# Kernel tuning notes

Hardware: AMD Instinct MI355X
Metric: run time of the kernel (lower is better)

The kernel has to match this reference:

```python
import jax
import jax.numpy as jnp
from jax import lax
import numpy as np


D_MODEL = 1024
BATCH = 32
SEQ = 2048
DEPTH = 1

D_MIX = D_MODEL
D_ATTN = D_MIX // 2
D_HGRN = D_MIX - D_ATTN
ATTN_HEAD_DIM = 64
N_ATTN_HEADS = D_ATTN // ATTN_HEAD_DIM
HGRN_EXPAND = 128
N_HGRN_HEADS = D_HGRN // HGRN_EXPAND
HGRN_VDIM = D_HGRN // N_HGRN_HEADS
D_FF = 128 * ((8 * D_MODEL // 3 + 127) // 128)
N_MOD = 9
Q_BLOCK = 128
HGRN_CHUNK = 64
FFN_RES = 0.5
EPS = 1e-6
IN_SIZES = (D_ATTN, D_ATTN, D_ATTN, N_ATTN_HEADS, D_HGRN, D_HGRN, D_HGRN, D_HGRN)


def _rms(x, g):
    xf = x.astype(jnp.float32)
    y = xf * lax.rsqrt(jnp.mean(xf * xf, axis=-1, keepdims=True) + EPS)
    return (y * g.astype(jnp.float32)).astype(x.dtype)


def _modulate(x, g, shift, scale):
    return _rms(x, g) * (1 + scale[:, None, :]) + shift[:, None, :]


def _swiglu(h, w_in, w_out):
    gate, up = jnp.split(h @ w_in, 2, axis=-1)
    return (jax.nn.silu(gate) * up) @ w_out


def _forgetting_attention(q, k, v, fg_logit, q_g, k_g):
    B, S, H, Dh = q.shape
    q = _rms(q, q_g).transpose(0, 2, 1, 3)
    k = _rms(k, k_g).transpose(0, 2, 1, 3)
    v = v.transpose(0, 2, 1, 3)
    logf = jax.nn.log_sigmoid(fg_logit.astype(jnp.float32))
    F = jnp.cumsum(logf, axis=1).transpose(0, 2, 1)
    scale = Dh ** -0.5
    outs = []
    for blk in range(S // Q_BLOCK):
        q0 = blk * Q_BLOCK
        L = q0 + Q_BLOCK
        s = jnp.einsum('bhqd,bhkd->bhqk', q[:, :, q0:L], k[:, :, :L],
                       preferred_element_type=jnp.float32) * scale
        s = s + F[:, :, q0:L, None] - F[:, :, None, :L]
        qpos = q0 + jnp.arange(Q_BLOCK)
        kpos = jnp.arange(L)
        s = jnp.where(kpos[None, :] <= qpos[:, None], s, -jnp.inf)
        p = jax.nn.softmax(s, axis=-1)
        outs.append(jnp.einsum('bhqk,bhkd->bhqd', p.astype(v.dtype), v[:, :, :L]))
    o = jnp.concatenate(outs, axis=2)
    return o.transpose(0, 2, 1, 3).reshape(B, S, H * Dh)


def _hgrn2(q, f_logit, i, lb):
    B, S, H, K = q.shape
    V = i.shape[-1]
    z = f_logit.astype(jnp.float32)
    lbf = lb.astype(jnp.float32).reshape(H, K)
    logf = jnp.logaddexp(jnp.log(lbf), jnp.log1p(-lbf) + jax.nn.log_sigmoid(z))
    kk = (1 - lbf) * jax.nn.sigmoid(-z)
    qf = jax.nn.silu(q.astype(jnp.float32))
    C = HGRN_CHUNK
    NC = S // C

    def to_chunks(t):
        return t.reshape(B, NC, C, H, t.shape[-1]).transpose(1, 0, 3, 2, 4)

    xs = (to_chunks(qf), to_chunks(kk), to_chunks(i.astype(jnp.float32)), to_chunks(logf))
    causal = jnp.tril(jnp.ones((C, C), dtype=bool))

    def step(state, inp):
        qb, kb, vb, gb = inp
        b = jnp.cumsum(gb, axis=2)
        o_inter = jnp.einsum('bhck,bhkv->bhcv', qb * jnp.exp(b), state)
        diff = b[:, :, :, None, :] - b[:, :, None, :, :]
        decay = jnp.exp(jnp.where(causal[:, :, None], diff, -jnp.inf))
        A = jnp.einsum('bhtk,bhsk,bhtsk->bhts', qb, kb, decay)
        o_intra = jnp.einsum('bhts,bhsv->bhtv', A, vb)
        b_last = b[:, :, -1:, :]
        new_state = (jnp.exp(b_last[:, :, 0, :])[..., None] * state
                     + jnp.einsum('bhsk,bhsv->bhkv', kb * jnp.exp(b_last - b), vb))
        return new_state, o_inter + o_intra

    s0 = jnp.zeros((B, H, K, V), jnp.float32)
    _, o = lax.scan(step, s0, xs)
    return o.transpose(1, 0, 3, 2, 4).reshape(B, S, H, V).astype(q.dtype)


def _hybrid_mixer(h, w_in, b_fgate, q_g, k_g, attn_out_g, lb, hgrn_out_g, w_out):
    B, S, _ = h.shape
    proj = h @ w_in
    idx = np.cumsum(IN_SIZES)[:-1].tolist()
    qa, ka, va, fg, qh, fh, ih, gh = jnp.split(proj, idx, axis=-1)
    heads_a = lambda t: t.reshape(B, S, N_ATTN_HEADS, ATTN_HEAD_DIM)
    o_a = _forgetting_attention(heads_a(qa), heads_a(ka), heads_a(va), fg + b_fgate, q_g, k_g)
    o_a = _rms(o_a, attn_out_g)
    heads_k = lambda t: t.reshape(B, S, N_HGRN_HEADS, HGRN_EXPAND)
    o_h = _hgrn2(heads_k(qh), heads_k(fh), ih.reshape(B, S, N_HGRN_HEADS, HGRN_VDIM), lb)
    o_h = _rms(o_h, hgrn_out_g.reshape(N_HGRN_HEADS, HGRN_VDIM)).reshape(B, S, D_HGRN)
    o_h = o_h * jax.nn.silu(gh)
    return jnp.concatenate([o_a, o_h], axis=-1) @ w_out


def setup_inputs(seed: int = 0) -> dict:
    key = jax.random.key(seed)
    ks = jax.random.split(key, 24)
    f32 = jnp.float32
    nrm = lambda k, shape, s: s * jax.random.normal(k, shape, f32)
    L = DEPTH
    w_in_mix = jnp.concatenate([
        nrm(ks[9], (L, D_MODEL, 3 * D_ATTN), D_MODEL ** -0.5),
        nrm(ks[10], (L, D_MODEL, N_ATTN_HEADS), 0.1 * D_MODEL ** -0.5),
        nrm(ks[11], (L, D_MODEL, 4 * D_HGRN), D_MODEL ** -0.5)], axis=-1)
    return {
        'x': nrm(ks[0], (BATCH, SEQ, D_MODEL), 1.0),
        'c': nrm(ks[1], (BATCH, D_MODEL), 1.0),
        'w_ada': nrm(ks[2], (L, D_MODEL, N_MOD * D_MODEL), 0.5 * D_MODEL ** -0.5),
        'b_ada': nrm(ks[3], (L, N_MOD * D_MODEL), 0.02),
        'g_norm1': 1 + nrm(ks[4], (L, D_MODEL), 0.02),
        'ffn1_w_in': nrm(ks[5], (L, D_MODEL, 2 * D_FF), D_MODEL ** -0.5),
        'ffn1_w_out': nrm(ks[6], (L, D_FF, D_MODEL), D_FF ** -0.5),
        'g_norm_mix': 1 + nrm(ks[7], (L, D_MODEL), 0.02),
        'w_in_mix': w_in_mix,
        'b_fgate': jax.random.uniform(ks[12], (L, N_ATTN_HEADS), f32, 1.0, 4.0),
        'q_norm_g': 1 + nrm(ks[13], (L, ATTN_HEAD_DIM), 0.02),
        'k_norm_g': 1 + nrm(ks[14], (L, ATTN_HEAD_DIM), 0.02),
        'attn_out_g': 1 + nrm(ks[15], (L, D_ATTN), 0.02),
        'hgrn_lb_logits': nrm(ks[16], (DEPTH + 1, D_HGRN), 0.1),
        'hgrn_out_g': 1 + nrm(ks[17], (L, D_HGRN), 0.02),
        'w_out_mix': nrm(ks[18], (L, D_MIX, D_MODEL), D_MIX ** -0.5),
        'g_norm2': 1 + nrm(ks[19], (L, D_MODEL), 0.02),
        'ffn2_w_in': nrm(ks[20], (L, D_MODEL, 2 * D_FF), D_MODEL ** -0.5),
        'ffn2_w_out': nrm(ks[21], (L, D_FF, D_MODEL), D_FF ** -0.5),
    }


def reference(x, c, w_ada, b_ada, g_norm1, ffn1_w_in, ffn1_w_out, g_norm_mix, w_in_mix,
              b_fgate, q_norm_g, k_norm_g, attn_out_g, hgrn_lb_logits, hgrn_out_g,
              w_out_mix, g_norm2, ffn2_w_in, ffn2_w_out):
    lb_all = jnp.cumsum(jax.nn.softmax(hgrn_lb_logits.astype(jnp.float32), axis=0), axis=0)
    cs = jax.nn.silu(c)
    for l in range(DEPTH):
        mod = cs @ w_ada[l] + b_ada[l]
        sh1, sc1, gt1, shm, scm, gtm, sh2, sc2, gt2 = jnp.split(mod, N_MOD, axis=-1)
        h = _modulate(x, g_norm1[l], sh1, sc1)
        x = x + FFN_RES * gt1[:, None, :] * _swiglu(h, ffn1_w_in[l], ffn1_w_out[l])
        h = _modulate(x, g_norm_mix[l], shm, scm)
        x = x + gtm[:, None, :] * _hybrid_mixer(h, w_in_mix[l], b_fgate[l], q_norm_g[l], k_norm_g[l],
                                                attn_out_g[l], lb_all[l], hgrn_out_g[l], w_out_mix[l])
        h = _modulate(x, g_norm2[l], sh2, sc2)
        x = x + FFN_RES * gt2[:, None, :] * _swiglu(h, ffn2_w_in[l], ffn2_w_out[l])
    return x
```

## Files before the change

### kernel.hip

```cpp
#include <hip/hip_runtime.h>
#include <hip/hip_cooperative_groups.h>
#include <cstdio>
#include <cstdint>
namespace cg = cooperative_groups;
namespace pg8 {
#define PG8_LAS __attribute__((address_space(3)))
typedef unsigned short bf16_t;
typedef short bf16x8 __attribute__((ext_vector_type(8)));
typedef float f32x4 __attribute__((ext_vector_type(4)));
typedef unsigned u32x4 __attribute__((ext_vector_type(4)));
constexpr int BM = 256, BK = 64, HALF = 128, HTB = HALF * BK * 2  , STAGE_BYTES = 8 * HTB, NXCD = 8, WGM = 8;

__host__ __device__ __forceinline__ int lds_byte(int r, int c) { const int st = (r >> 4) * 2 + (c >> 5), rr = r & 15, cc = c & 31, ob = rr * 64 + cc * 2; return st * 1024 + (ob ^ (((ob >> 9) & 1) << 5)); }
__host__ __device__ __forceinline__ void stage_rc(int b, int& R, int& C) { const int st = b / 1024, sb = b % 1024, swz = sb ^ (((sb >> 9) & 1) << 5); R = (st >> 1) * 16 + swz / 64; C = (st & 1) * 32 + (swz % 64) / 2; }
__host__ __device__ __forceinline__ int perm32(int rho) { const int n = rho >> 4, i = rho & 15; return 8 * (i >> 2) + 4 * n + (i & 3); }

struct Unit { int pm, pn; };
struct Gemm { const bf16_t* A; const bf16_t* Bt; int M, N, K; };

struct StaticOrder {
    int nM, nN, nwg, G, c;
    __host__ __device__ void init(int M, int N, int G_, int c_) { nM = M / BM; nN = N / BM; nwg = nM * nN; G = G_; c = c_; }
    __host__ __device__ bool next(int i, Unit& u) const {
        const long L = (long)i * G + c; if (L >= nwg) return false;
// ... 313 lines not shown

#ifndef ATTN_STORE16
#define ATTN_STORE16(p,v) (*(u32x4*)(p)=(v))
#endif
template<int THRL> __device__ __forceinline__ void attn_unit(int b,int h,int qb,const bf16*Q,const bf16*__restrict__ K,const bf16*__restrict__ V,bf16*O,const float*__restrict__ Fg,float*__restrict__ ssq,char*shm){
  int tid_=threadIdx.x; asm volatile("":"+v"(tid_)); const int tid=tid_,lane=tid&63,r32=lane&31,hi=lane>>5; const int wid=__builtin_amdgcn_readfirstlane(tid>>6);
  const long rowbase=(long)b*SEQ; const int q0=qb*QB;
  const bf16*Qw=Q+(rowbase+q0+wid*QBLK)*DM+h*D;
  const bf16*Kh=K+rowbase*DM+h*D,*Vh=V+rowbase*DM+h*D;
  const lds_cptr shm3=(lds_cptr)shm;
  const unsigned lds0=(unsigned)(uintptr_t)shm;
  float*wsf=(float*)(shm+LDS_WS)+wid*64;
  const bf16*ksrc=Kh+(long)lane*DM+wid*8;
  const bf16*vsrc=Vh+(long)(16*(wid&3)+(lane>>2))*DM+(wid>>2)*32+(lane&3)*8;
  const unsigned kdst=lds0+LDS_K+wid*1024, vdst=lds0+LDS_V+wid*1024;
  #define DMA_K(t,slot) glds16(ksrc+(long)(t)*KVBLK*DM,(unsigned)__builtin_amdgcn_readfirstlane(kdst+(slot)))
  #define DMA_V(t,slot) glds16(vsrc+(long)(t)*KVBLK*DM,(unsigned)__builtin_amdgcn_readfirstlane(vdst+(slot)))
  const int vb0=(int)(lds0+LDS_V)+((lane>>4)&1)*32+(lane&3)*8+(4*hi+((lane&15)>>2))*64;
  const char*Kbase=shm+LDS_K; bf16x8 kf[8];
  const lds_cptr kp0=shm3+LDS_K+hi*1024+r32*16; const lds_cptr vp0=shm3+LDS_V+((lane>>4)&1)*32+(lane&3)*8+(4*hi+((lane&15)>>2))*64;
  const int NT=(q0+QB)/KVBLK;
  typedef __attribute__((address_space(3))) float lds_f; typedef float f32x4_t __attribute__((ext_vector_type(4)));
  lds_f*const ftab=(lds_f*)(shm3+LDS_FT);
  if(tid*4<q0+QB){ const f32x4_t fv_=*reinterpret_cast<const f32x4_t*>(Fg+tid*4); *(__attribute__((address_space(3))) f32x4_t*)(ftab+tid*4)=fv_; }
  DMA_K(0,0);DMA_V(0,0);DMA_K(1,SLOTB);
  bf16x8 qr[4];
  #pragma unroll
  for(int d0=0;d0<4;++d0)qr[d0]=*reinterpret_cast<const bf16x8*>(&Qw[(long)r32*DM+d0*16+hi*8]);
  float mhat=0.f,l_reg=0.f;f32x16 o[2];o[0]=f32x16{};o[1]=f32x16{};const f32x16 negm=f32x16{}; float negs=Fg[q0+wid*QBLK+r32];
  const int qrel=wid*QBLK+r32;
  #define CMASK(P0,P1,t) do{int jb_=(t)-(NT-4); if(jb_>=0)cmask(P0,P1,jb_,qrel,hi);}while(0)
  #define KBIAS(P0,P1,t) do{ const lds_f*ft_=ftab+64*(t)+4*hi; \
    _Pragma("unroll") for(int g_=0;g_<4;++g_){ { const f32x4_t a_=*(const __attribute__((address_space(3))) f32x4_t*)(ft_+8*g_); \
      _Pragma("unroll") for(int e_=0;e_<4;++e_){P0[4*g_+e_]+=(negs-a_[e_]);} } SBAR(); { const f32x4_t b_=*(const __attribute__((address_space(3))) f32x4_t*)(ft_+32+8*g_); \
      _Pragma("unroll") for(int e_=0;e_<4;++e_){P1[4*g_+e_]+=(negs-b_[e_]);} } SBAR(); } }while(0)
  bool resc=false;
  #define START(P0,P1) do{ const float rm=rowmax(P0,P1); resc=false; \
    { const float dl=rm; mhat=fadd_s(mhat,dl); \
      _Pragma("unroll") for(int r=0;r<16;++r){P0[r]=fsub_s(P0[r],dl);P1[r]=fsub_s(P1[r],dl);} \
      negs-=dl; } \
    _Pragma("unroll") for(int r=0;r<16;++r)P0[r]=__builtin_amdgcn_exp2f(P0[r]); }while(0)
  #define RESC() do{ if(resc){ asm volatile("s_waitcnt lgkmcnt(0)":::"memory"); \
      _Pragma("unroll") for(int d_=0;d_<2;++d_) _Pragma("unroll") for(int r=0;r<16;++r)o[d_][r]*=wsf[crow(r,hi)]; } }while(0)
  f32x16 pA0,pA1,pB0,pB1;
  int sl_prev=0,sl_cur=0,sl_next=SLOTB;
  #define ROT() do{sl_prev=sl_cur;sl_cur=sl_next;sl_next=(sl_next==(NSLOT-1)*SLOTB)?0:sl_next+SLOTB;}while(0)
  DMA_K(2,2*SLOTB);
  WAIT_BAR(3);
  qkt(pA0,pA1,Kbase,qr,negm,r32,hi);asm volatile("s_nop 15\n\ts_nop 7":"+v"(pA0),"+v"(pA1));KBIAS(pA0,pA1,0);CMASK(pA0,pA1,0);
  START(pA0,pA1);
  _Pragma("unroll") for(int r=0;r<16;++r)pA1[r]=__builtin_amdgcn_exp2f(pA1[r]);
  WAIT_BAR(0);
  DMA_K(3,0);DMA_V(1,SLOTB);
  ROT();
  kload8(kf,kp0+sl_cur);
  WAIT_BAR(2);
  s16x4 vlo[8],vhi[8]; u32x4 pw0,pw1,pw2,pw3;
  #define PKW(P,B) cvtpk_s(P[B],P[B+1])
  #define PAF(k) __builtin_bit_cast(bf16x8,pw##k)
  #define VFR(i) (bf16x8){vlo[i][0],vlo[i][1],vlo[i][2],vlo[i][3],vhi[i][0],vhi[i][1],vhi[i][2],vhi[i][3]}
  #define PIN(x) asm volatile("":"+v"(x))
  #define MX3(a,b,c) __builtin_fmaxf(__builtin_fmaxf((a),(b)),(c))
  #define GAPA(MF,A0,A1,A2,A3,W0,W1,PW) do{ MF; sacc+=A0; sacc+=A1; sacc+=A2; sacc+=A3; PIN(sacc); W0; W1; PIN(PW); SBAR(); }while(0)
  #define EX(v) __builtin_amdgcn_exp2f(v)
  #define GAPB(MF,X,B) do{ MF; X[B]=EX(X[B]); X[B+1]=EX(X[B+1]); X[B+2]=EX(X[B+2]); X[B+3]=EX(X[B+3]); PIN(X); SBAR(); }while(0)
  #define VRD(i) do{ vlo[i]=vtr(vp_+(((i)>>2)*4096+((i)&3)*1024)); vhi[i]=vtr(vp_+(((i)>>2)*4096+((i)&3)*1024+512)); }while(0)
  #define KRD(G,j) do{ if(G){ kload2(kf,kp0+sl_next,j); SBAR(); } }while(0)
  #define STEP(C0,C1,P0,P1,t,GK,GV,GL) do{ SBAR(); \
// ... 75 lines not shown
      float s2=0.f; _Pragma("unroll") for(int e=0;e<4;++e){ const float lo_=__uint_as_float(v[e]<<16), hi_=__uint_as_float(v[e]&0xffff0000u); s2+=lo_*lo_+hi_*hi_; }
      s2+=__shfl_xor(s2,1); s2+=__shfl_xor(s2,2); s2+=__shfl_xor(s2,4); if(ch==0)sq[(long)row*NHEAD]=s2; } }
  asm volatile("s_waitcnt lgkmcnt(0)\n\ts_barrier":::"memory");
  #undef DMA_K
  #undef KBIAS
  #undef DMA_V
  #undef CMASK
  #undef START
  #undef RESC
  #undef ROT
}
constexpr int ATTN_LDS_BYTES=LDS_BYTES;
#undef SBAR
#undef WAIT_BAR
}
namespace hg {
#define HLAS __attribute__((address_space(3)))
typedef short bf16x8 __attribute__((ext_vector_type(8)));
typedef short v4i16_t __attribute__((ext_vector_type(4)));
typedef float f32x16 __attribute__((ext_vector_type(16)));
typedef float f32x4 __attribute__((ext_vector_type(4)));
typedef unsigned u32x4 __attribute__((ext_vector_type(4)));
typedef float f32x2_t __attribute__((ext_vector_type(2))); typedef __bf16 bf16x2_t __attribute__((ext_vector_type(2)));
typedef unsigned short bf16_t;
__device__ __forceinline__ unsigned cvtpk(float lo, float hi) { f32x2_t v = {lo, hi}; bf16x2_t b = __builtin_convertvector(v, bf16x2_t); return __builtin_bit_cast(unsigned, b); }
__device__ __forceinline__ unsigned off_b(unsigned row, unsigned ch) { return 272u * row + 16u * ch; }
__device__ __forceinline__ int crow(int reg, int h) { return (reg & 3) + 8 * (reg >> 2) + 4 * h; }
__device__ __forceinline__ bf16x8 pack8(const f32x16& x, int s) {
    u32x4 p; p.x = cvtpk(x[8 * s], x[8 * s + 1]); p.y = cvtpk(x[8 * s + 2], x[8 * s + 3]); p.z = cvtpk(x[8 * s + 4], x[8 * s + 5]); p.w = cvtpk(x[8 * s + 6], x[8 * s + 7]);
    return __builtin_bit_cast(bf16x8, p);
}
__device__ __forceinline__ v4i16_t trd(HLAS const unsigned char* p) { return __builtin_amdgcn_ds_read_tr16_b64_v4i16((HLAS v4i16_t*)p); }
#define HMFMA(a, b, c) __builtin_amdgcn_mfma_f32_32x32x16_bf16((a), (b), (c), 0, 0, 0)
constexpr int IMG_ONE = 64 * 272, IMG_QT = 0, IMG_QP = IMG_ONE, IMG_KH = 2 * IMG_ONE, IMG_VV = 3 * IMG_ONE, IMG_BYTES = 4 * IMG_ONE, AUX_BYTES = 2560, OB_PITCH = 132;
constexpr int NCH = 32, CH = 64, PITCH = 512, OPITCH = 1024;

__device__ __forceinline__ void hgrn_unit(int unit, const bf16_t* QF, const bf16_t* KK, const bf16_t* VI, const bf16_t* GH, bf16_t* OC, HLAS unsigned char* lds, HLAS unsigned char* aux0) {
    int tid_ = threadIdx.x; asm volatile("" : "+v"(tid_));
    const int tid = tid_, lane = tid & 63, wid = __builtin_amdgcn_readfirstlane(tid >> 6), g = wid >> 2, gw = wid & 3, gt = tid & 255;
    const int bh = unit * 2 + g, b = bh >> 2, h = bh & 3, r32 = lane & 31, hh = lane >> 5;
    HLAS unsigned char* img = lds + g * IMG_BYTES;
    HLAS float* segtot = (HLAS float*)(aux0 + g * AUX_BYTES);
    HLAS float* dec = segtot + 512;
    HLAS float* OB = (HLAS float*)img;
    const size_t rowbase = (size_t)b * 2048; const int cb = h * 128;
    const int blk = (lane >> 4) & 1, tq = (lane & 15) >> 2, tp = lane & 3;
    f32x16 S[4];
#pragma unroll
    for (int i = 0; i < 4; ++i) S[i] = f32x16{};
    unsigned kk2[16], qf2[16]; u32x4 v16[4], g16[4];
#define HG_LOAD_RAW(c) do { const size_t r0_ = rowbase + (size_t)(c) * CH; \
        _Pragma("unroll") for (int i = 0; i < 16; ++i) { const size_t o_ = (r0_ + 16 * gw + i) * PITCH + cb + 2 * lane; kk2[i] = *(const unsigned*)(KK + o_); qf2[i] = *(const unsigned*)(QF + o_); } \
        } while (0)
    HG_LOAD_RAW(0);
    for (int c = 0; c < NCH; ++c) {
        { const size_t r0 = rowbase + (size_t)c * CH;
#pragma unroll
          for (int j = 0; j < 4; ++j) { const int idx = gt + 256 * j; v16[j] = *(const u32x4*)(VI + (r0 + (idx >> 4)) * PITCH + cb + 8 * (idx & 15)); } }
        float bl0[16], bl1[16]; float a0 = 0.f, a1 = 0.f;
#pragma unroll
        for (int i = 0; i < 16; ++i) { const float k0 = __uint_as_float(kk2[i] << 16), k1 = __uint_as_float(kk2[i] & 0xffff0000u);
            a0 += __logf(fmaxf(1.0f - k0, 1e-30f)); a1 += __logf(fmaxf(1.0f - k1, 1e-30f)); bl0[i] = a0; bl1[i] = a1; }
        *(HLAS f32x2_t*)(segtot + gw * 128 + 2 * lane) = (f32x2_t){a0, a1};
        __syncthreads();
        float p0 = 0.f, p1 = 0.f, t0 = 0.f, t1 = 0.f;
#pragma unroll
        for (int w = 0; w < 4; ++w) { const f32x2_t s = *(HLAS const f32x2_t*)(segtot + w * 128 + 2 * lane); if (w < gw) { p0 += s.x; p1 += s.y; } t0 += s.x; t1 += s.y; }
        const float ei0 = __expf(fminf(-t0, 80.f)), ei1 = __expf(fminf(-t1, 80.f));
        if (gw == 0) *(HLAS f32x2_t*)(dec + 2 * lane) = (f32x2_t){__expf(t0), __expf(t1)};
        {
            const int k = 2 * lane, k16 = k & 15, ng = (((k16 >> 2) & 1) << 1) | (k16 >> 3), pos = (k & ~15) + (ng << 2) + (k16 & 3);
            const unsigned chn = (unsigned)(k >> 3), bn = (unsigned)((k & 7) * 2), chp = (unsigned)(pos >> 3), bp = (unsigned)((pos & 7) * 2);
#pragma unroll
            for (int i = 0; i < 16; ++i) { const unsigned row = 16 * gw + i;
                const float k0 = __uint_as_float(kk2[i] << 16), k1 = __uint_as_float(kk2[i] & 0xffff0000u), q0 = __uint_as_float(qf2[i] << 16), q1 = __uint_as_float(qf2[i] & 0xffff0000u);
                const float e0 = __expf(p0 + bl0[i]), e1 = __expf(p1 + bl1[i]);
                const float l0 = fminf(fmaxf(e0 * ei0, 1e-30f), 1e30f), l1 = fminf(fmaxf(e1 * ei1, 1e-30f), 1e30f);
                *(HLAS unsigned*)(img + IMG_QT + off_b(row, chp) + bp) = cvtpk(q0 * e0, q1 * e1);
                *(HLAS unsigned*)(img + IMG_QP + off_b(row, chn) + bn) = cvtpk(q0 * l0, q1 * l1);
                *(HLAS unsigned*)(img + IMG_KH + off_b(row, chn) + bn) = cvtpk(k0 * __builtin_amdgcn_rcpf(l0), k1 * __builtin_amdgcn_rcpf(l1)); }
        }
#pragma unroll
        for (int j = 0; j < 4; ++j) { const int idx = gt + 256 * j; *(HLAS u32x4*)(img + IMG_VV + off_b(idx >> 4, idx & 15)) = v16[j]; }
        __syncthreads();
        if (c + 1 < NCH) HG_LOAD_RAW(c + 1);
        __builtin_amdgcn_sched_barrier(0);
        f32x16 o[2]; o[0] = f32x16{}; o[1] = f32x16{};
#pragma unroll
        for (int kb = 0; kb < 4; ++kb) { const bf16x8 sb0 = pack8(S[kb], 0), sb1 = pack8(S[kb], 1);
#pragma unroll
            for (int tb = 0; tb < 2; ++tb) {
                const bf16x8 a0f = *(HLAS const bf16x8*)(img + IMG_QT + off_b(32 * tb + r32, 4 * kb + hh));
                const bf16x8 a1f = *(HLAS const bf16x8*)(img + IMG_QT + off_b(32 * tb + r32, 4 * kb + 2 + hh));
                o[tb] = HMFMA(a0f, sb0, o[tb]); o[tb] = HMFMA(a1f, sb1, o[tb]); }
            __builtin_amdgcn_sched_barrier(0); }
#pragma unroll
        for (int tb = 0; tb < 2; ++tb)
#pragma unroll
            for (int sb = 0; sb <= tb; ++sb) { f32x16 X = f32x16{};
#pragma unroll
                for (int ks = 0; ks < 8; ++ks) { const bf16x8 af = *(HLAS const bf16x8*)(img + IMG_KH + off_b(32 * sb + r32, 2 * ks + hh)), bf = *(HLAS const bf16x8*)(img + IMG_QP + off_b(32 * tb + r32, 2 * ks + hh));
                    X = HMFMA(af, bf, X); }
                if (sb == tb) {
#pragma unroll
                    for (int r = 0; r < 16; ++r) if (crow(r, hh) > r32) X[r] = 0.f; }
#pragma unroll
                for (int ss = 0; ss < 2; ++ss) { const bf16x8 xa = pack8(X, ss);
                    const unsigned rw = 32 * sb + 16 * ss + 4 * hh + tq;
                    const v4i16_t lo = trd(img + IMG_VV + off_b(rw, 4 * gw + 2 * blk + (tp >> 1)) + 8 * (tp & 1)), hi = trd(img + IMG_VV + off_b(rw + 8, 4 * gw + 2 * blk + (tp >> 1)) + 8 * (tp & 1));
                    const bf16x8 vb = (bf16x8){lo[0], lo[1], lo[2], lo[3], hi[0], hi[1], hi[2], hi[3]};
                    o[tb] = HMFMA(xa, vb, o[tb]); }
                __builtin_amdgcn_sched_barrier(0); }
#pragma unroll
        for (int kb = 0; kb < 4; ++kb)
#pragma unroll
            for (int g4 = 0; g4 < 4; ++g4) { const f32x4 d = *(HLAS const f32x4*)(dec + 32 * kb + 8 * g4 + 4 * hh);
#pragma unroll
                for (int e = 0; e < 4; ++e) S[kb][4 * g4 + e] *= d[e]; }
#pragma unroll
        for (int ss = 0; ss < 4; ++ss) { const unsigned rw = 16 * ss + 8 * hh + tq;
            const v4i16_t vlo = trd(img + IMG_VV + off_b(rw, 4 * gw + 2 * blk + (tp >> 1)) + 8 * (tp & 1)), vhi = trd(img + IMG_VV + off_b(rw + 4, 4 * gw + 2 * blk + (tp >> 1)) + 8 * (tp & 1));
            const bf16x8 vb = (bf16x8){vlo[0], vlo[1], vlo[2], vlo[3], vhi[0], vhi[1], vhi[2], vhi[3]};
#pragma unroll
            for (int kb = 0; kb < 4; ++kb) {
                const v4i16_t klo = trd(img + IMG_KH + off_b(rw, 4 * kb + 2 * blk + (tp >> 1)) + 8 * (tp & 1)), khi = trd(img + IMG_KH + off_b(rw + 4, 4 * kb + 2 * blk + (tp >> 1)) + 8 * (tp & 1));
                const bf16x8 ka = (bf16x8){klo[0], klo[1], klo[2], klo[3], khi[0], khi[1], khi[2], khi[3]};
                S[kb] = HMFMA(ka, vb, S[kb]); }
            __builtin_amdgcn_sched_barrier(0); }
        __syncthreads();
        { const size_t r0 = rowbase + (size_t)c * CH + (gt >> 2);
#pragma unroll
          for (int j = 0; j < 4; ++j) g16[j] = *(const u32x4*)(GH + r0 * PITCH + cb + 32 * (gt & 3) + 8 * j); }
#pragma unroll
        for (int tb = 0; tb < 2; ++tb)
#pragma unroll
            for (int r = 0; r < 16; ++r) OB[(32 * tb + crow(r, hh)) * OB_PITCH + 32 * gw + r32] = o[tb][r];
        __syncthreads();
        { const int t = gt >> 2, qd = gt & 3; f32x4 ov[8]; float ss = 0.f;
#pragma unroll
          for (int j = 0; j < 8; ++j) { ov[j] = *(HLAS const f32x4*)(OB + t * OB_PITCH + 32 * qd + 4 * j); ss += (ov[j][0] * ov[j][0] + ov[j][1] * ov[j][1]) + (ov[j][2] * ov[j][2] + ov[j][3] * ov[j][3]); }
          ss += __shfl_xor(ss, 1); ss += __shfl_xor(ss, 2);
          const float rs = 1.0f / sqrtf(ss * (1.0f / 128.0f) + 1e-6f);
          bf16_t* op = OC + (rowbase + (size_t)c * CH + t) * OPITCH + 512 + cb + 32 * qd;
#pragma unroll
          for (int j = 0; j < 4; ++j) { u32x4 w;
#pragma unroll
              for (int e = 0; e < 4; ++e) { const float ga = __uint_as_float(g16[j][e] << 16), gb = __uint_as_float(g16[j][e] & 0xffff0000u);
                  const int f = 2 * e; const f32x4 va = ov[2 * j + (f >> 2)];
                  w[e] = cvtpk(va[f & 3] * rs * ga, va[(f & 3) + 1] * rs * gb); }
              *(u32x4*)(op + 8 * j) = w; } }
    }
    __syncthreads();
#undef HG_LOAD_RAW
}
#undef HMFMA
}
#define GAS __attribute__((address_space(1)))
#define LAS __attribute__((address_space(3)))
typedef unsigned short bf16;
typedef unsigned v4u __attribute__((ext_vector_type(4)));
typedef float f32x4 __attribute__((ext_vector_type(4)));
constexpr int T_ = 65536, D_ = 1024, FF_ = 2816, SEQ_ = 2048, NB_ = 32, NMOD_ = 9216, NMIX_ = 3584;
constexpr size_t MiB = 1u << 20;
constexpr size_t WS_CTL = 0, WS_MOD = 2 * MiB, WS_WFG = 4 * MiB, WS_LF = 5 * MiB, WS_SSQ = 7 * MiB, WS_FL2 = 9 * MiB - 0 * MiB;
constexpr size_t WS_W1IN = 12 * MiB, WS_W1OUT = 23 * MiB, WS_WMIX = 29 * MiB, WS_WOUT = 36 * MiB, WS_W2IN = 38 * MiB, WS_W2OUT = 49 * MiB;
constexpr size_t WS_XN = 64 * MiB, WS_H = 192 * MiB, WS_X2 = 640 * MiB, WS_END = 896 * MiB;
constexpr size_t SEGSTRIDE = (size_t)T_ * 512;
static_assert(WS_FL2 + 2 * MiB <= WS_W1IN && WS_W2OUT + 6 * MiB <= WS_XN, "ws map");
constexpr int RING_BYTES = 131072, MISC_OFF = 2 * hg::IMG_BYTES, HG_AUX_OFF = MISC_OFF + 1024, LDS_BYTES = 147456;
static_assert(HG_AUX_OFF + 2 * hg::AUX_BYTES <= LDS_BYTES && attn_body::ATTN_LDS_BYTES <= RING_BYTES, "LDS map");
constexpr float LOG2E = 1.4426950408889634f;

struct Frame {
    LAS unsigned char* lds; volatile LAS unsigned* MISC;
    int tid, lane, wave, G;
    const float* in[19]; float* out; unsigned char* ws;
};
__device__ __forceinline__ float wave_sum(float v) {
#pragma unroll
    for (int o = 1; o < 64; o <<= 1) v += __shfl_xor(v, o);
    return v;
}
__device__ __forceinline__ unsigned f2bf(float f) { unsigned u = __builtin_bit_cast(unsigned, f); return (u + 0x7fffu + ((u >> 16) & 1u)) >> 16; }
__device__ __forceinline__ unsigned pk2(float lo, float hi) { return f2bf(lo) | (f2bf(hi) << 16); }
#define LDS_WAIT() asm volatile("s_waitcnt lgkmcnt(0)" ::: "memory")

__device__ __forceinline__ void tr_item(const float* W, int ldw, int K, int k0, int n_src0, bf16* WT, int dst_row0, const float* ka, const float* kb, LAS float* scr, int lane) {
#pragma unroll 8
    for (int i = 0; i < 32; ++i) { const int kk = 2 * i + (lane >> 5); float w = W[(size_t)(k0 + kk) * ldw + n_src0 + (lane & 31)];
        if (ka) { const int k = k0 + kk; w *= (k < 512) ? ka[k] : kb[k - 512]; }
        scr[kk * 33 + (lane & 31)] = w; }
    LDS_WAIT(); asm volatile("" ::: "memory");
    const int c = lane & 7;
#pragma unroll
    for (int j = 0; j < 4; ++j) { const int n = (lane >> 3) + 8 * j; const LAS float* s = scr + (8 * c) * 33 + n;
        v4u o; o.x = pk2(s[0 * 33], s[1 * 33]); o.y = pk2(s[2 * 33], s[3 * 33]); o.z = pk2(s[4 * 33], s[5 * 33]); o.w = pk2(s[6 * 33], s[7 * 33]);
        *(v4u*)(WT + (size_t)(dst_row0 + n) * K + k0 + 8 * c) = o; }
    LDS_WAIT(); asm volatile("" ::: "memory");
}
__device__ __forceinline__ void p0_ffn_in_item(const float* W, bf16* WT, int r, LAS float* scr, int lane) {
    const int kb = r / 176, nb = r % 176, ns = 32 * nb; int dst;
    if (ns < FF_) dst = 256 * (ns / 128) + (ns % 128); else { const int c = ns - FF_; dst = 256 * (c / 128) + 128 + (c % 128); }
    tr_item(W, 2 * FF_, D_, 64 * kb, ns, WT, dst, nullptr, nullptr, scr, lane);
}
__device__ __forceinline__ void p0_mix_item(const float* W, bf16* WT, int r, LAS float* scr, int lane) {
    const int kb = r / 112, db = r % 112, seg = db >> 4, t = 32 * (db & 15), half = t >> 8, tt = t & 255;
    int feat = t; if (seg < 2) { const int bj = tt >> 7, wc = (tt & 127) >> 5; feat = 256 * half + 64 * wc + 32 * bj; }
    const int srcb = (seg < 3) ? 512 * seg : 1544 + 512 * (seg - 3);
    tr_item(W, 3592, D_, 64 * kb, srcb + feat, WT, 32 * db, nullptr, nullptr, scr, lane);
}
__device__ __forceinline__ void p0_prologue(Frame& F0) {
    Frame F = F0; { int t_ = threadIdx.x; asm volatile("" : "+v"(t_)); F.tid = t_; F.lane = t_ & 63; }
    float* mod = (float*)(F.ws + WS_MOD);
    for (int item = blockIdx.x; item < NMOD_ / 64; item += F.G) {
        LAS float* cs = (LAS float*)F.lds;
        for (int i = F.tid; i < NB_ * D_; i += 512) { const float c = F.in[1][i]; cs[i] = c / (1.0f + __expf(-c)); }
        __syncthreads();
        const int col = item * 64 + F.lane, k0 = F.wave * 128;
// ... 70 lines not shown
                for (int h = 1; h < 8; ++h) z = (F.lane == h) ? d[h] : z;
                if (F.lane < 8) { z += F.in[9][F.lane]; ((float*)(F.ws + WS_LF))[(size_t)r * 8 + F.lane] = fminf(z, 0.f) - __logf(1.0f + __expf(-fabsf(z))); }
            }
        }
    }
    if (MODE == 1) __syncthreads();
}
__device__ __forceinline__ void fscan_phase(Frame& F0) {
    Frame F = F0; { int t_ = threadIdx.x; asm volatile("" : "+v"(t_)); F.tid = t_; F.lane = t_ & 63; }
    const float* LF = (const float*)(F.ws + WS_LF); float* FL2 = (float*)(F.ws + WS_FL2);
    LAS float* wsum = (LAS float*)F.lds;
    for (int bh = blockIdx.x; bh < 256; bh += F.G) { const int b = bh >> 3, h = bh & 7;
        float p[4]; float a = 0.f;
#pragma unroll
        for (int i = 0; i < 4; ++i) { a += LF[((size_t)b * SEQ_ + 4 * F.tid + i) * 8 + h]; p[i] = a; }
        float incl = a;
#pragma unroll
        for (int o = 1; o < 64; o <<= 1) { const float t = __shfl_up(incl, o); if (F.lane >= o) incl += t; }
        if (F.lane == 63) wsum[F.wave] = incl;
        __syncthreads();
        float woff = 0.f;
#pragma unroll
        for (int w = 0; w < 8; ++w) woff += (w < F.wave) ? wsum[w] : 0.f;
        const float ex = woff + incl - a;
        f32x4 o4; o4[0] = (ex + p[0]) * LOG2E; o4[1] = (ex + p[1]) * LOG2E; o4[2] = (ex + p[2]) * LOG2E; o4[3] = (ex + p[3]) * LOG2E;
        *(f32x4*)(FL2 + (size_t)bh * SEQ_ + 4 * F.tid) = o4;
        __syncthreads();
    }
}

#ifndef PHASE_MASK
#define PHASE_MASK 0x7ff
#endif
#define PH(k) if constexpr (((PHASE_MASK) >> (k)) & 1)
struct Args { const float* in[19]; float* out; unsigned char* ws; int pad0, pad1; };
__global__ void __launch_bounds__(512, 2) fwd_mega(Args args) {
    extern __shared__ __attribute__((aligned(16))) unsigned char lds[];
    cg::grid_group grid = cg::this_grid();
    Frame F;
    F.lds = (LAS unsigned char*)lds; F.MISC = (volatile LAS unsigned*)(F.lds + MISC_OFF);
    F.tid = threadIdx.x; F.lane = F.tid & 63; F.wave = __builtin_amdgcn_readfirstlane(F.tid >> 6); F.G = gridDim.x;
#pragma unroll
    for (int i = 0; i < 19; ++i) F.in[i] = args.in[i];
    F.out = args.out; F.ws = args.ws;
    unsigned char* ws = args.ws;
    float* mod = (float*)(ws + WS_MOD);
    bf16* XN = (bf16*)(ws + WS_XN); bf16* HB = (bf16*)(ws + WS_H); bf16* PJ = (bf16*)(ws + WS_H); float* X2 = (float*)(ws + WS_X2);
    const int bid = (int)blockIdx.x;

    PH(0) p0_prologue(F);
    grid.sync();
    PH(1) norm_phase<0>(F, F.in[0], F.in[4], 0, 1);
    grid.sync();
    PH(2) { pg8::Gemm g{XN, (const bf16*)(ws + WS_W1IN), T_, 2 * FF_, D_}; pg8::StaticOrder S; S.init(T_, 2 * FF_, F.G, bid);
      pg8::EpiSwiGLU E{HB, FF_};
      pg8::gemm_phase<pg8::EpiSwiGLU, pg8::StaticOrder, true, true>(F.lds, g, S, E); }
    grid.sync();
    PH(3) { pg8::Gemm g{HB, (const bf16*)(ws + WS_W1OUT), T_, D_, FF_}; pg8::StaticOrder S; S.init(T_, D_, F.G, bid);
      pg8::EpiResid<false> E{F.in[0], F.out, mod + 2 * D_, 0.5f, nullptr};
      pg8::gemm_phase<pg8::EpiResid<false>, pg8::StaticOrder, true, true>(F.lds, g, S, E); }
    grid.sync();
    PH(4) norm_phase<1>(F, F.out, F.in[7], 3, 4);
    grid.sync();
    PH(5) fscan_phase(F);
    PH(5) { pg8::Gemm g{XN, (const bf16*)(ws + WS_WMIX), T_, NMIX_, D_}; pg8::StaticOrder S; S.init(T_, NMIX_, F.G, bid);
      pg8::EpiMix E{PJ, SEGSTRIDE, F.in[10], F.in[11], F.in[13], attn_body::C2};
      pg8::gemm_phase<pg8::EpiMix, pg8::StaticOrder, true, true>(F.lds, g, S, E); }
    grid.sync();
    PH(6) {
        unsigned* q = (unsigned*)(ws + WS_CTL);
        const attn_body::bf16* Qp = (const attn_body::bf16*)PJ; const attn_body::bf16* Kp = Qp + SEGSTRIDE; const attn_body::bf16* Vp = Qp + 2 * SEGSTRIDE;
        for (;;) {
            if (threadIdx.x == 0) F.MISC[0] = atomicAdd(q, 1u);
            __syncthreads();
            const int idx = (int)F.MISC[0];
            __syncthreads();
            if (idx >= 64 + 2048) break;
            if (idx < 64) { if constexpr (!(((PHASE_MASK) >> 11) & 1)) hg::hgrn_unit(idx, PJ + 3 * SEGSTRIDE, PJ + 4 * SEGSTRIDE, PJ + 5 * SEGSTRIDE, PJ + 6 * SEGSTRIDE, XN, F.lds, F.lds + HG_AUX_OFF); }
            else if constexpr (!(((PHASE_MASK) >> 12) & 1)) { const int a = idx - 64, qb = 7 - (a >> 8), bh = a & 255;
                attn_body::attn_unit<8>(bh >> 3, bh & 7, qb, Qp, Kp, Vp, (attn_body::bf16*)XN, (const float*)(ws + WS_FL2) + (size_t)bh * SEQ_, (float*)(ws + WS_SSQ), (char*)lds); }
        }
    }
    grid.sync();
    PH(7) { pg8::Gemm g{XN, (const bf16*)(ws + WS_WOUT), T_, D_, D_}; pg8::StaticOrder S; S.init(T_, D_, F.G, bid);
      pg8::EpiResid<true> E{F.out, X2, mod + 5 * D_, 1.0f, (const float*)(ws + WS_SSQ)};
      pg8::gemm_phase<pg8::EpiResid<true>, pg8::StaticOrder, true, true>(F.lds, g, S, E); }
    grid.sync();
    PH(8) norm_phase<0>(F, X2, F.in[16], 6, 7);
    grid.sync();
    PH(9) { pg8::Gemm g{XN, (const bf16*)(ws + WS_W2IN), T_, 2 * FF_, D_}; pg8::StaticOrder S; S.init(T_, 2 * FF_, F.G, bid);
      pg8::EpiSwiGLU E{HB, FF_};
      pg8::gemm_phase<pg8::EpiSwiGLU, pg8::StaticOrder, true, true>(F.lds, g, S, E); }
    grid.sync();
    PH(10) { pg8::Gemm g{HB, (const bf16*)(ws + WS_W2OUT), T_, D_, FF_}; pg8::StaticOrder S; S.init(T_, D_, F.G, bid);
      pg8::EpiResid<false> E{X2, F.out, mod + 8 * D_, 0.5f, nullptr};
      pg8::gemm_phase<pg8::EpiResid<false>, pg8::StaticOrder, true, true>(F.lds, g, S, E); }
}

extern "C" void kernel_launch(void* const* d_in, const int* in_sizes, int n_in, void* d_out, int out_size, void* d_ws, size_t ws_size, hipStream_t stream) {
    static int grid = 0;
    if (grid == 0) {
        int dev = 0, cus = 0, per_cu = 0;
        if (n_in != 19 || out_size != T_ * D_ || ws_size < WS_END) { fprintf(stderr, "kernel_launch: unexpected shapes (n_in %d out %d ws %zu)\n", n_in, out_size, ws_size); grid = -1; return; }
        (void)hipGetDevice(&dev);
        (void)hipDeviceGetAttribute(&cus, hipDeviceAttributeMultiprocessorCount, dev);
        (void)hipFuncSetAttribute((const void*)fwd_mega, hipFuncAttributeMaxDynamicSharedMemorySize, LDS_BYTES);
        (void)hipOccupancyMaxActiveBlocksPerMultiprocessor(&per_cu, (const void*)fwd_mega, 512, LDS_BYTES);
        (void)hipGetLastError();
        grid = cus > 0 ? cus : 256;
        fprintf(stderr, "kernel_launch: cus %d per_cu %d grid %d ws %zu\n", cus, per_cu, grid, ws_size);
    }
    if (grid < 0) return;
    (void)hipMemsetAsync((char*)d_ws + WS_CTL, 0, 4096, stream);
    Args a{};
    for (int i = 0; i < 19; ++i) a.in[i] = (const float*)d_in[i];
    a.out = (float*)d_out; a.ws = (unsigned char*)d_ws;
    void* args[] = {&a};
    hipError_t e = hipLaunchCooperativeKernel((const void*)fwd_mega, dim3(grid), dim3(512), args, LDS_BYTES, stream);
    if (e != hipSuccess) fprintf(stderr, "cooperative launch failed: %s (grid %d)\n", hipGetErrorString(e), grid);
}
```

Before: 3.632 ms.

## Replace grid syncs with hierarchical XCD barrier and per-XCD work queues

```diff
diff --git a/kernel.hip b/kernel.hip
--- a/kernel.hip
+++ b/kernel.hip
@@ -369,8 +369,8 @@
   #define CMASK(P0,P1,t) do{int jb_=(t)-(NT-4); if(jb_>=0)cmask(P0,P1,jb_,qrel,hi);}while(0)
   #define KBIAS(P0,P1,t) do{ const lds_f*ft_=ftab+64*(t)+4*hi; \
     _Pragma("unroll") for(int g_=0;g_<4;++g_){ { const f32x4_t a_=*(const __attribute__((address_space(3))) f32x4_t*)(ft_+8*g_); \
-      _Pragma("unroll") for(int e_=0;e_<4;++e_){P0[4*g_+e_]+=(negs-a_[e_]);} } SBAR(); { const f32x4_t b_=*(const __attribute__((address_space(3))) f32x4_t*)(ft_+32+8*g_); \
-      _Pragma("unroll") for(int e_=0;e_<4;++e_){P1[4*g_+e_]+=(negs-b_[e_]);} } SBAR(); } }while(0)
+      _Pragma("unroll") for(int e_=0;e_<4;++e_){P0[4*g_+e_]+=(negs-a_[e_]);} } { const f32x4_t b_=*(const __attribute__((address_space(3))) f32x4_t*)(ft_+32+8*g_); \
+      _Pragma("unroll") for(int e_=0;e_<4;++e_){P1[4*g_+e_]+=(negs-b_[e_]);} } } }while(0)
   bool resc=false;
   #define START(P0,P1) do{ const float rm=rowmax(P0,P1); resc=false; \
     { const float dl=rm; mhat=fadd_s(mhat,dl); \
@@ -512,6 +512,7 @@
 }
 __device__ __forceinline__ v4i16_t trd(HLAS const unsigned char* p) { return __builtin_amdgcn_ds_read_tr16_b64_v4i16((HLAS v4i16_t*)p); }
 #define HMFMA(a, b, c) __builtin_amdgcn_mfma_f32_32x32x16_bf16((a), (b), (c), 0, 0, 0)
+#define HG_BAR() do { asm volatile("s_waitcnt lgkmcnt(0)" ::: "memory"); __builtin_amdgcn_s_barrier(); asm volatile("" ::: "memory"); } while (0)
 constexpr int IMG_ONE = 64 * 272, IMG_QT = 0, IMG_QP = IMG_ONE, IMG_KH = 2 * IMG_ONE, IMG_VV = 3 * IMG_ONE, IMG_BYTES = 4 * IMG_ONE, AUX_BYTES = 2560, OB_PITCH = 132;
 constexpr int NCH = 32, CH = 64, PITCH = 512, OPITCH = 1024;
 
@@ -542,7 +543,7 @@
         for (int i = 0; i < 16; ++i) { const float k0 = __uint_as_float(kk2[i] << 16), k1 = __uint_as_float(kk2[i] & 0xffff0000u);
             a0 += __logf(fmaxf(1.0f - k0, 1e-30f)); a1 += __logf(fmaxf(1.0f - k1, 1e-30f)); bl0[i] = a0; bl1[i] = a1; }
         *(HLAS f32x2_t*)(segtot + gw * 128 + 2 * lane) = (f32x2_t){a0, a1};
-        __syncthreads();
+        HG_BAR();
         float p0 = 0.f, p1 = 0.f, t0 = 0.f, t1 = 0.f;
 #pragma unroll
         for (int w = 0; w < 4; ++w) { const f32x2_t s = *(HLAS const f32x2_t*)(segtot + w * 128 + 2 * lane); if (w < gw) { p0 += s.x; p1 += s.y; } t0 += s.x; t1 += s.y; }
@@ -562,7 +563,10 @@
         }
 #pragma unroll
         for (int j = 0; j < 4; ++j) { const int idx = gt + 256 * j; *(HLAS u32x4*)(img + IMG_VV + off_b(idx >> 4, idx & 15)) = v16[j]; }
-        __syncthreads();
+        HG_BAR();
+        { const size_t r0 = rowbase + (size_t)c * CH + (gt >> 2);
+#pragma unroll
+          for (int j = 0; j < 4; ++j) g16[j] = *(const u32x4*)(GH + r0 * PITCH + cb + 32 * (gt & 3) + 8 * j); }
         if (c + 1 < NCH) HG_LOAD_RAW(c + 1);
         __builtin_amdgcn_sched_barrier(0);
         f32x16 o[2]; o[0] = f32x16{}; o[1] = f32x16{};
@@ -607,15 +611,12 @@
                 const bf16x8 ka = (bf16x8){klo[0], klo[1], klo[2], klo[3], khi[0], khi[1], khi[2], khi[3]};
                 S[kb] = HMFMA(ka, vb, S[kb]); }
             __builtin_amdgcn_sched_barrier(0); }
-        __syncthreads();
-        { const size_t r0 = rowbase + (size_t)c * CH + (gt >> 2);
-#pragma unroll
-          for (int j = 0; j < 4; ++j) g16[j] = *(const u32x4*)(GH + r0 * PITCH + cb + 32 * (gt & 3) + 8 * j); }
+        HG_BAR();
 #pragma unroll
         for (int tb = 0; tb < 2; ++tb)
 #pragma unroll
             for (int r = 0; r < 16; ++r) OB[(32 * tb + crow(r, hh)) * OB_PITCH + 32 * gw + r32] = o[tb][r];
-        __syncthreads();
+        HG_BAR();
         { const int t = gt >> 2, qd = gt & 3; f32x4 ov[8]; float ss = 0.f;
 #pragma unroll
           for (int j = 0; j < 8; ++j) { ov[j] = *(HLAS const f32x4*)(OB + t * OB_PITCH + 32 * qd + 4 * j); ss += (ov[j][0] * ov[j][0] + ov[j][1] * ov[j][1]) + (ov[j][2] * ov[j][2] + ov[j][3] * ov[j][3]); }
@@ -634,6 +635,7 @@
 #undef HG_LOAD_RAW
 }
 #undef HMFMA
+#undef HG_BAR
 }
 #define GAS __attribute__((address_space(1)))
 #define LAS __attribute__((address_space(3)))
@@ -664,6 +666,73 @@
 __device__ __forceinline__ unsigned f2bf(float f) { unsigned u = __builtin_bit_cast(unsigned, f); return (u + 0x7fffu + ((u >> 16) & 1u)) >> 16; }
 __device__ __forceinline__ unsigned pk2(float lo, float hi) { return f2bf(lo) | (f2bf(hi) << 16); }
 #define LDS_WAIT() asm volatile("s_waitcnt lgkmcnt(0)" ::: "memory")
+#define XB_TMO      128
+#define XB_XCNT(j)  (256  + 64 * (j))
+#define XB_XSUB(j)  (1280 + 64 * (j))
+#define XB_XGEN(j)  (2304 + 64 * (j))
+#define XB_TOP      3328
+#define XB_TOPGEN   3392
+#define XCD_BAR_WORDS 3456
+#define XB_SPIN_CAP (1u << 18)
+
+__device__ __forceinline__ unsigned xb_ld(unsigned* p)              { return __hip_atomic_load(p, __ATOMIC_RELAXED, __HIP_MEMORY_SCOPE_AGENT); }
+__device__ __forceinline__ unsigned xb_add(unsigned* p, unsigned v) { return __hip_atomic_fetch_add(p, v, __ATOMIC_RELAXED, __HIP_MEMORY_SCOPE_AGENT); }
+__device__ __forceinline__ unsigned xb_xcc_id() { return (unsigned)__builtin_amdgcn_s_getreg((3 << 11) | 20) & 0xFu; }
+#define XB_SPIN(cond, bar) do { unsigned _sp = 0; while (cond) { __builtin_amdgcn_s_sleep(1); \
+    if ((++_sp & 255u) == 0u) { if (xb_ld(&(bar)[XB_TMO])) break; if (_sp > XB_SPIN_CAP) { atomicAdd(&(bar)[XB_TMO], 1u); break; } } } } while (0)
+
+struct XcdBarrier {
+    unsigned* bar; unsigned x;
+    volatile LAS unsigned* st;
+};
+
+__device__ __forceinline__ XcdBarrier xcd_barrier_post(unsigned* bar, volatile LAS unsigned* st) {
+    XcdBarrier b; b.bar = bar; b.x = xb_xcc_id(); b.st = st;
+    if (threadIdx.x == 0) (void)xb_add(&bar[XB_XCNT(b.x)], 1u);
+    return b;
+}
+__device__ __forceinline__ void xcd_barrier_complete(unsigned* bar, unsigned x, unsigned& nloc, unsigned& nx) {
+    const unsigned G = gridDim.x * gridDim.y * gridDim.z;
+    unsigned sum, cnt, mine, sp = 0u;
+    for (;;) {
+        sum = 0u; cnt = 0u; mine = 0u;
+#pragma unroll
+        for (unsigned j = 0; j < 16; ++j) { const unsigned c = xb_ld(&bar[XB_XCNT(j)]); sum += c; cnt += (c > 0u) ? 1u : 0u; mine = (j == x) ? c : mine; }
+        if (sum == G) break;
+        __builtin_amdgcn_s_sleep(1);
+        if ((++sp & 255u) == 0u) { if (xb_ld(&bar[XB_TMO])) break; if (sp > XB_SPIN_CAP) { atomicAdd(&bar[XB_TMO], 1u); break; } }
+    }
+    nloc = mine > 0u ? mine : 1u; nx = cnt > 0u ? cnt : 1u;
+}
+
+__device__ __forceinline__ void xcd_barrier(const XcdBarrier& b) {
+    asm volatile("s_waitcnt vmcnt(0)" ::: "memory");
+    __syncthreads();
+    if (threadIdx.x == 0) {
+        unsigned* bar = b.bar;
+        __builtin_amdgcn_s_waitcnt(0);
+        unsigned nloc = b.st[0], nx = b.st[1];
+        if (nloc == 0u) { xcd_barrier_complete(bar, b.x, nloc, nx); b.st[0] = nloc; b.st[1] = nx; }
+        const unsigned old = xb_add(&bar[XB_XSUB(b.x)], 1u);
+        const unsigned gen = old / nloc;
+        if (old + 1u == (gen + 1u) * nloc) {
+            __builtin_amdgcn_fence(__ATOMIC_RELEASE, "agent");
+            asm volatile("s_waitcnt vmcnt(0)" ::: "memory");
+            const unsigned og = xb_add(&bar[XB_TOP], 1u);
+            const unsigned tg = og / nx;
+            if (og + 1u == (tg + 1u) * nx) xb_add(&bar[XB_TOPGEN], 1u);
+            else XB_SPIN(xb_ld(&bar[XB_TOPGEN]) == tg, bar);
+            __builtin_amdgcn_fence(__ATOMIC_ACQUIRE, "agent");
+            xb_add(&bar[XB_XGEN(b.x)], 1u);
+            asm volatile("s_waitcnt vmcnt(0)" ::: "memory");
+        } else {
+            XB_SPIN(xb_ld(&bar[XB_XGEN(b.x)]) == gen, bar);
+            __builtin_amdgcn_fence(__ATOMIC_ACQUIRE, "agent");
+            asm volatile("s_waitcnt vmcnt(0)" ::: "memory");
+        }
+    }
+    __syncthreads();
+}
 
 __device__ __forceinline__ void tr_item(const float* W, int ldw, int K, int k0, int n_src0, bf16* WT, int dst_row0, const float* ka, const float* kb, LAS float* scr, int lane) {
 #pragma unroll 8
@@ -800,7 +869,13 @@
 #ifndef PHASE_MASK
 #define PHASE_MASK 0x7ff
 #endif
-#define PH(k) if constexpr (((PHASE_MASK) >> (k)) & 1)
+#ifndef P6SEL
+#define P6SEL 0
+#endif
+#ifndef REPEAT_MASK
+#define REPEAT_MASK 0
+#endif
+#define PH(k) if constexpr (((PHASE_MASK) >> (k)) & 1) for (int rep_ = 0; rep_ < 1 + (((REPEAT_MASK) >> (k)) & 1); ++rep_)
 struct Args { const float* in[19]; float* out; unsigned char* ws; int pad0, pad1; };
 __global__ void __launch_bounds__(512, 2) fwd_mega(Args args) {
     extern __shared__ __attribute__((aligned(16))) unsigned char lds[];
@@ -815,51 +890,61 @@
     float* mod = (float*)(ws + WS_MOD);
     bf16* XN = (bf16*)(ws + WS_XN); bf16* HB = (bf16*)(ws + WS_H); bf16* PJ = (bf16*)(ws + WS_H); float* X2 = (float*)(ws + WS_X2);
     const int bid = (int)blockIdx.x;
+    if (threadIdx.x < 16) F.MISC[threadIdx.x] = 0u;
+    __syncthreads();
+    const XcdBarrier xbar = xcd_barrier_post((unsigned*)(ws + WS_CTL + 16384), F.MISC + 8);
+#define GSYNC() xcd_barrier(xbar)
 
     PH(0) p0_prologue(F);
     grid.sync();
+#ifdef SYNC_PROBE
+    for (int i_ = 0; i_ < 20; ++i_) grid.sync();
+#endif
     PH(1) norm_phase<0>(F, F.in[0], F.in[4], 0, 1);
-    grid.sync();
+    GSYNC();
     PH(2) { pg8::Gemm g{XN, (const bf16*)(ws + WS_W1IN), T_, 2 * FF_, D_}; pg8::StaticOrder S; S.init(T_, 2 * FF_, F.G, bid);
       pg8::EpiSwiGLU E{HB, FF_};
       pg8::gemm_phase<pg8::EpiSwiGLU, pg8::StaticOrder, true, true>(F.lds, g, S, E); }
-    grid.sync();
+    GSYNC();
     PH(3) { pg8::Gemm g{HB, (const bf16*)(ws + WS_W1OUT), T_, D_, FF_}; pg8::StaticOrder S; S.init(T_, D_, F.G, bid);
       pg8::EpiResid<false> E{F.in[0], F.out, mod + 2 * D_, 0.5f, nullptr};
       pg8::gemm_phase<pg8::EpiResid<false>, pg8::StaticOrder, true, true>(F.lds, g, S, E); }
-    grid.sync();
+    GSYNC();
     PH(4) norm_phase<1>(F, F.out, F.in[7], 3, 4);
-    grid.sync();
+    GSYNC();
     PH(5) fscan_phase(F);
     PH(5) { pg8::Gemm g{XN, (const bf16*)(ws + WS_WMIX), T_, NMIX_, D_}; pg8::StaticOrder S; S.init(T_, NMIX_, F.G, bid);
       pg8::EpiMix E{PJ, SEGSTRIDE, F.in[10], F.in[11], F.in[13], attn_body::C2};
       pg8::gemm_phase<pg8::EpiMix, pg8::StaticOrder, true, true>(F.lds, g, S, E); }
-    grid.sync();
+    GSYNC();
     PH(6) {
-        unsigned* q = (unsigned*)(ws + WS_CTL);
+        const int xl = bid & 7;
+        unsigned* q = (unsigned*)(ws + WS_CTL) + 1024 * rep_ + 64 * xl;
         const attn_body::bf16* Qp = (const attn_body::bf16*)PJ; const attn_body::bf16* Kp = Qp + SEGSTRIDE; const attn_body::bf16* Vp = Qp + 2 * SEGSTRIDE;
         for (;;) {
             if (threadIdx.x == 0) F.MISC[0] = atomicAdd(q, 1u);
             __syncthreads();
             const int idx = (int)F.MISC[0];
             __syncthreads();
-            if (idx >= 64 + 2048) break;
-            if (idx < 64) { if constexpr (!(((PHASE_MASK) >> 11) & 1)) hg::hgrn_unit(idx, PJ + 3 * SEGSTRIDE, PJ + 4 * SEGSTRIDE, PJ + 5 * SEGSTRIDE, PJ + 6 * SEGSTRIDE, XN, F.lds, F.lds + HG_AUX_OFF); }
-            else if constexpr (!(((PHASE_MASK) >> 12) & 1)) { const int a = idx - 64, qb = 7 - (a >> 8), bh = a & 255;
-                attn_body::attn_unit<8>(bh >> 3, bh & 7, qb, Qp, Kp, Vp, (attn_body::bf16*)XN, (const float*)(ws + WS_FL2) + (size_t)bh * SEQ_, (float*)(ws + WS_SSQ), (char*)lds); }
+            if (idx >= 8 + 128) break;
+            if (idx < 8) { if (!(rep_ == 1 && P6SEL == 2)) hg::hgrn_unit(xl + 8 * idx, PJ + 3 * SEGSTRIDE, PJ + 4 * SEGSTRIDE, PJ + 5 * SEGSTRIDE, PJ + 6 * SEGSTRIDE, XN, F.lds, F.lds + HG_AUX_OFF); }
+            else if (!(rep_ == 1 && P6SEL == 1)) { const int a = idx - 8, bh = xl + 8 * (a >> 2), p = a & 3;
+                const float* Fg = (const float*)(ws + WS_FL2) + (size_t)bh * SEQ_;
+                attn_body::attn_unit<90>(bh >> 3, bh & 7, 7 - p, Qp, Kp, Vp, (attn_body::bf16*)XN, Fg, (float*)(ws + WS_SSQ), (char*)lds);
+                attn_body::attn_unit<90>(bh >> 3, bh & 7, p, Qp, Kp, Vp, (attn_body::bf16*)XN, Fg, (float*)(ws + WS_SSQ), (char*)lds); }
         }
     }
-    grid.sync();
+    GSYNC();
     PH(7) { pg8::Gemm g{XN, (const bf16*)(ws + WS_WOUT), T_, D_, D_}; pg8::StaticOrder S; S.init(T_, D_, F.G, bid);
       pg8::EpiResid<true> E{F.out, X2, mod + 5 * D_, 1.0f, (const float*)(ws + WS_SSQ)};
       pg8::gemm_phase<pg8::EpiResid<true>, pg8::StaticOrder, true, true>(F.lds, g, S, E); }
-    grid.sync();
+    GSYNC();
     PH(8) norm_phase<0>(F, X2, F.in[16], 6, 7);
-    grid.sync();
+    GSYNC();
     PH(9) { pg8::Gemm g{XN, (const bf16*)(ws + WS_W2IN), T_, 2 * FF_, D_}; pg8::StaticOrder S; S.init(T_, 2 * FF_, F.G, bid);
       pg8::EpiSwiGLU E{HB, FF_};
       pg8::gemm_phase<pg8::EpiSwiGLU, pg8::StaticOrder, true, true>(F.lds, g, S, E); }
-    grid.sync();
+    GSYNC();
     PH(10) { pg8::Gemm g{HB, (const bf16*)(ws + WS_W2OUT), T_, D_, FF_}; pg8::StaticOrder S; S.init(T_, D_, F.G, bid);
       pg8::EpiResid<false> E{X2, F.out, mod + 8 * D_, 0.5f, nullptr};
       pg8::gemm_phase<pg8::EpiResid<false>, pg8::StaticOrder, true, true>(F.lds, g, S, E); }
@@ -879,7 +964,7 @@
         fprintf(stderr, "kernel_launch: cus %d per_cu %d grid %d ws %zu\n", cus, per_cu, grid, ws_size);
     }
     if (grid < 0) return;
-    (void)hipMemsetAsync((char*)d_ws + WS_CTL, 0, 4096, stream);
+    (void)hipMemsetAsync((char*)d_ws + WS_CTL, 0, 65536, stream);
     Args a{};
     for (int i = 0; i < 19; ++i) a.in[i] = (const float*)d_in[i];
     a.out = (float*)d_out; a.ws = (unsigned char*)d_ws;
```

Measured after the change: 3.421 ms, median of 2. -5.8%, faster.
